# Kernel tuning notes

Hardware: AMD Instinct MI355X
Metric: run time of the kernel (lower is better)

The kernel has to match this reference:

```python
"""Hybrid chunk-causal streaming-encoder layer (DEPTH layers, here 1).

Per layer (Conformer macaron around a Griffin-style gated parallel mixer):
  x = x + 1/2 * SwiGLU(RMSNorm(x))
  h = RMSNorm(x)
  [A | B | C] = h @ W_in (single combined projection, columns partitioned by head group)
    A: differential attention, 4 heads, rotary, QK-norm, block-causal chunk mask
    B: chunked band attention (own chunk + 8 previous chunks), clipped relative-position bias, QK-norm
    C: cross-attention into 256 memory tokens, 4 heads, QK-norm
  y = sum_i sigmoid(h W_g + b_g)_i * (o_i W_branch_i);  x = x + y W_out
  x = x + 1/2 * SwiGLU(RMSNorm(x))
  x = RMSNorm(x)   (Conformer block-final norm)
Inputs: x (BATCH, SEQ, D_MODEL) f32, mem (BATCH, 256, D_MODEL) f32, per-layer parameters stacked on a leading DEPTH axis.
Output: (BATCH, SEQ, D_MODEL).
"""
import math
import jax, jax.numpy as jnp
from jax import lax
import numpy as np

D_MODEL = 1024
BATCH = 8
SEQ = 4096
DEPTH = 1

CHUNK = 64
Q_BLOCK = 128
N_MEM = 256
HEAD_DIM = 64
A_HEADS = 4
A_QK_DIM = HEAD_DIM
A_V_DIM = 2 * HEAD_DIM
B_HEADS = 8
B_DIM = HEAD_DIM
B_LEFT_CHUNKS = 8
B_BAND = B_LEFT_CHUNKS + 1
REL_CLIP = 128
C_HEADS = 4
C_DIM = 128
D_FF = 2816
ROPE_THETA = 10000.0
EPS = 1e-6
NEG = -1e30
N_BRANCH = 3

A_Q = A_HEADS * 2 * A_QK_DIM
A_V = A_HEADS * A_V_DIM
B_W = B_HEADS * B_DIM
C_W = C_HEADS * C_DIM
BRANCH_W = 512
IN_COLS = 2 * A_Q + A_V + 3 * B_W + C_W


def rmsnorm(x, g):
    xf = x.astype(jnp.float32)
    y = xf * lax.rsqrt(jnp.mean(xf * xf, axis=-1, keepdims=True) + EPS)
    return (y * g.astype(jnp.float32)).astype(x.dtype)


def rope(x):
    s, d = x.shape[1], x.shape[-1]
    half = d // 2
    inv = ROPE_THETA ** (-jnp.arange(half, dtype=jnp.float32) / half)
    ang = jnp.arange(s, dtype=jnp.float32)[:, None] * inv[None, :]
    shp = (1, s) + (1,) * (x.ndim - 3) + (half,)
    cos, sin = jnp.cos(ang).reshape(shp), jnp.sin(ang).reshape(shp)
    xf = x.astype(jnp.float32)
    x1, x2 = xf[..., :half], xf[..., half:]
    return jnp.concatenate([x1 * cos - x2 * sin, x2 * cos + x1 * sin], axis=-1).astype(x.dtype)


def swiglu(h, wg, wu, wd):
    return (jax.nn.silu(h @ wg) * (h @ wu)) @ wd


def diff_attention(q, k, v, lam, lambda_init, sub_gain):
    b, s, h = q.shape[0], q.shape[1], q.shape[2]
    scale = A_QK_DIM ** -0.5
    chunk_id = jnp.arange(s) // CHUNK
    outs = []
    for i in range(s // Q_BLOCK):
        q0, q1 = i * Q_BLOCK, (i + 1) * Q_BLOCK
        kb, vb = k[:, :q1], v[:, :q1]
        sc = jnp.einsum('bqhcd,bkhcd->bhcqk', q[:, q0:q1], kb).astype(jnp.float32) * scale
        mask = chunk_id[q0:q1, None] >= chunk_id[None, :q1]
        sc = jnp.where(mask[None, None, None], sc, NEG)
        p = jax.nn.softmax(sc, axis=-1)
        a = p[:, :, 0] - lam * p[:, :, 1]
        outs.append(jnp.einsum('bhqk,bkhd->bqhd', a.astype(v.dtype), vb))
    o = jnp.concatenate(outs, axis=1)
    o = rmsnorm(o, sub_gain) * (1.0 - lambda_init)
    return o.reshape(b, s, h * A_V_DIM)


def chunk_band_attention(q, k, v, rel_table):
    b, s, h, d = q.shape
    nc = s // CHUNK
    scale = d ** -0.5
    qc = q.reshape(b, nc, CHUNK, h, d)
    pad = ((0, 0), (B_LEFT_CHUNKS, 0), (0, 0), (0, 0), (0, 0))
    kp = jnp.pad(k.reshape(b, nc, CHUNK, h, d), pad)
    vp = jnp.pad(v.reshape(b, nc, CHUNK, h, d), pad)
    band_idx = jnp.arange(nc)[:, None] + jnp.arange(B_BAND)[None, :]
    kb = kp[:, band_idx].reshape(b, nc, B_BAND * CHUNK, h, d)
    vb = vp[:, band_idx].reshape(b, nc, B_BAND * CHUNK, h, d)
    sc = jnp.einsum('bcqhd,bckhd->bchqk', qc, kb).astype(jnp.float32) * scale
    qpos = jnp.arange(CHUNK) + B_LEFT_CHUNKS * CHUNK
    kpos = jnp.arange(B_BAND * CHUNK)
    rel = jnp.clip(qpos[:, None] - kpos[None, :], -REL_CLIP, REL_CLIP) + REL_CLIP
    sc = sc + rel_table.astype(jnp.float32)[:, rel][None, None]
    valid = jnp.repeat(band_idx >= B_LEFT_CHUNKS, CHUNK, axis=1)
    sc = jnp.where(valid[None, :, None, None, :], sc, NEG)
    p = jax.nn.softmax(sc, axis=-1)
    o = jnp.einsum('bchqk,bckhd->bcqhd', p.astype(v.dtype), vb)
    return o.reshape(b, s, h * d)


def memory_attention(q, mk, mv):
    b, s, h, d = q.shape
    sc = jnp.einsum('bshd,bmhd->bhsm', q, mk).astype(jnp.float32) * (d ** -0.5)
    p = jax.nn.softmax(sc, axis=-1)
    return jnp.einsum('bhsm,bmhd->bshd', p.astype(mv.dtype), mv).reshape(b, s, h * d)


def setup_inputs(seed: int = 0) -> dict:
    key = jax.random.key(seed)
    ks = iter(jax.random.split(key, 40))
    L, D, F = DEPTH, D_MODEL, D_FF

    def w(shape, fan_in):
        return jax.random.normal(next(ks), shape, jnp.float32) * (fan_in ** -0.5)

    def gain(shape):
        return 1.0 + 0.01 * jax.random.normal(next(ks), shape, jnp.float32)

    def small(shape, s):
        return s * jax.random.normal(next(ks), shape, jnp.float32)

    return {
        "x": jax.random.normal(next(ks), (BATCH, SEQ, D), jnp.float32),
        "mem": jax.random.normal(next(ks), (BATCH, N_MEM, D), jnp.float32),
        "ffn1_norm": gain((L, D)),
        "ffn1_wg": w((L, D, F), D),
        "ffn1_wu": w((L, D, F), D),
        "ffn1_wd": w((L, F, D), F),
        "mix_norm": gain((L, D)),
        "w_in": w((L, D, IN_COLS), D),
        "a_q_norm": gain((L, A_QK_DIM)),
        "a_k_norm": gain((L, A_QK_DIM)),
        "a_lambda": small((L, 4, A_QK_DIM), 0.1),
        "a_sub_norm": gain((L, A_V_DIM)),
        "b_q_norm": gain((L, B_DIM)),
        "b_k_norm": gain((L, B_DIM)),
        "b_rel_bias": small((L, B_HEADS, 2 * REL_CLIP + 1), 0.1),
        "mem_norm": gain((L, D)),
        "w_mem_kv": w((L, D, 2 * C_W), D),
        "c_q_norm": gain((L, C_DIM)),
        "c_k_norm": gain((L, C_DIM)),
        "w_gate": w((L, D, N_BRANCH * D), D),
        "b_gate": small((L, N_BRANCH * D), 0.01),
        "w_branch": w((L, N_BRANCH, BRANCH_W, D), BRANCH_W),
        "w_out": w((L, D, D), D),
        "ffn2_norm": gain((L, D)),
        "ffn2_wg": w((L, D, F), D),
        "ffn2_wu": w((L, D, F), D),
        "ffn2_wd": w((L, F, D), F),
        "final_norm": gain((L, D)),
    }


def reference(x, mem, ffn1_norm, ffn1_wg, ffn1_wu, ffn1_wd, mix_norm, w_in,
              a_q_norm, a_k_norm, a_lambda, a_sub_norm, b_q_norm, b_k_norm, b_rel_bias,
              mem_norm, w_mem_kv, c_q_norm, c_k_norm, w_gate, b_gate, w_branch, w_out,
              ffn2_norm, ffn2_wg, ffn2_wu, ffn2_wd, final_norm):
    b, s, d = x.shape
    m = mem.shape[1]
    split_at = list(np.cumsum([A_Q, A_Q, A_V, B_W, B_W, B_W]))
    for l in range(DEPTH):
        x = x + 0.5 * swiglu(rmsnorm(x, ffn1_norm[l]), ffn1_wg[l], ffn1_wu[l], ffn1_wd[l])

        h = rmsnorm(x, mix_norm[l])
        proj = h @ w_in[l]
        aq, ak, av, bq, bk, bv, cq = jnp.split(proj, [int(i) for i in split_at], axis=-1)

        lambda_init = 0.8 - 0.6 * math.exp(-0.3 * l)
        lp = a_lambda[l].astype(jnp.float32)
        lam = jnp.exp(jnp.sum(lp[0] * lp[1])) - jnp.exp(jnp.sum(lp[2] * lp[3])) + lambda_init
        aq = rope(rmsnorm(aq.reshape(b, s, A_HEADS, 2, A_QK_DIM), a_q_norm[l]))
        ak = rope(rmsnorm(ak.reshape(b, s, A_HEADS, 2, A_QK_DIM), a_k_norm[l]))
        av = av.reshape(b, s, A_HEADS, A_V_DIM)
        o_a = diff_attention(aq, ak, av, lam, lambda_init, a_sub_norm[l])

        bq = rmsnorm(bq.reshape(b, s, B_HEADS, B_DIM), b_q_norm[l])
        bk = rmsnorm(bk.reshape(b, s, B_HEADS, B_DIM), b_k_norm[l])
        bv = bv.reshape(b, s, B_HEADS, B_DIM)
        o_b = chunk_band_attention(bq, bk, bv, b_rel_bias[l])

        mkv = rmsnorm(mem, mem_norm[l]) @ w_mem_kv[l]
        mk, mv = jnp.split(mkv, 2, axis=-1)
        mk = rmsnorm(mk.reshape(b, m, C_HEADS, C_DIM), c_k_norm[l])
        mv = mv.reshape(b, m, C_HEADS, C_DIM)
        cq = rmsnorm(cq.reshape(b, s, C_HEADS, C_DIM), c_q_norm[l])
        o_c = memory_attention(cq, mk, mv)

        gates = jax.nn.sigmoid(h @ w_gate[l] + b_gate[l]).reshape(b, s, N_BRANCH, d)
        branches = jnp.stack([o_a, o_b, o_c], axis=2)
        y = jnp.einsum('bsnc,ncd,bsnd->bsd', branches, w_branch[l], gates)
        x = x + y @ w_out[l]

        x = x + 0.5 * swiglu(rmsnorm(x, ffn2_norm[l]), ffn2_wg[l], ffn2_wu[l], ffn2_wd[l])
        x = rmsnorm(x, final_norm[l])
    return x
```

## Files before the change

### kernel.hip

```cpp
#include <hip/hip_runtime.h>
#include <cstdio>
#include <cstdint>
#include <cmath>
#include <type_traits>
namespace pg8 {
#define PG8_LAS __attribute__((address_space(3)))
typedef unsigned short bf16_t;
typedef short bf16x8 __attribute__((ext_vector_type(8)));
typedef float f32x4 __attribute__((ext_vector_type(4)));
typedef unsigned u32x4 __attribute__((ext_vector_type(4)));
constexpr int BM = 256, BK = 64, HALF = 128, HTB = HALF * BK * 2  , STAGE_BYTES = 8 * HTB, NXCD = 8;
#ifndef PG8_WGM
#define PG8_WGM 4
#endif
constexpr int WGM = PG8_WGM;

__host__ __device__ __forceinline__ int lds_byte(int r, int c) { const int st = (r >> 4) * 2 + (c >> 5), rr = r & 15, cc = c & 31, ob = rr * 64 + cc * 2; return st * 1024 + (ob ^ (((ob >> 9) & 1) << 5)); }
__host__ __device__ __forceinline__ void stage_rc(int b, int& R, int& C) { const int st = b / 1024, sb = b % 1024, swz = sb ^ (((sb >> 9) & 1) << 5); R = (st >> 1) * 16 + swz / 64; C = (st & 1) * 32 + (swz % 64) / 2; }
__host__ __device__ __forceinline__ int perm32(int rho) { const int n = rho >> 4, i = rho & 15; return 8 * (i >> 2) + 4 * n + (i & 3); }

struct Unit { int pm, pn; };
struct Gemm { const bf16_t* A; const bf16_t* Bt; int M, N, K; };

struct StaticOrder {
// ... 516 lines not shown
template <int NDK, int NDV, int KPB, int VPB, int MODE>
__device__ __forceinline__ void tile_compute(lcptr Kt, lcptr Vt, const bf16x8 (&qf)[NDK], f32x16 (&o)[NDV], float& mref, float& lrun, bool first,
                                             float rowscale, float cadd, const ALAS float* btab, int relbase, bool posbias, int lane, f32x16* cvec = nullptr) {
    const int r32 = lane & 31, hi = lane >> 5;
    lcptr kp = Kt + r32 * KPB + hi * 16;
    float c0 = -mref;
    if (MODE == 2) c0 = -mref * __builtin_amdgcn_rcpf(rowscale);
    if (MODE == 1) c0 = posbias ? -mref : cadd - mref;
    f32x16 p0, p1;
    if (MODE == 0) { p0 = *cvec; p1 = *cvec; }
    else {
#pragma unroll
        for (int r = 0; r < 16; ++r) { p0[r] = c0; p1[r] = c0; } }
#pragma unroll
    for (int d0 = 0; d0 < NDK; ++d0) {
        const bf16x8 a0 = *(const ALAS bf16x8*)(kp + d0 * 32), a1 = *(const ALAS bf16x8*)(kp + 32 * KPB + d0 * 32);
        p0 = ATT_MFMA(a0, qf[d0], p0); p1 = ATT_MFMA(a1, qf[d0], p1);
    }
    if (MODE == 2) {
#pragma unroll
        for (int r = 0; r < 16; ++r) { p0[r] *= rowscale; p1[r] *= rowscale; }
    }
    if (MODE == 1) {
        if (posbias) {
#pragma unroll
            for (int r = 0; r < 16; ++r) { const int kk = crow(r, hi); const int i0 = min(relbase - kk, 128) + 128, i1 = min(relbase - kk - 32, 128) + 128; p0[r] += btab[i0]; p1[r] += btab[i1]; }
        }
    }
    float ta = ATT_MX3(p0[0], p0[1], p1[0]), tb = ATT_MX3(p0[2], p0[3], p1[1]); ta = ATT_MX3(ta, p1[2], p1[3]);
#pragma unroll
    for (int r = 4; r < 16; r += 4) { ta = ATT_MX3(ta, p0[r], p0[r + 1]); tb = ATT_MX3(tb, p0[r + 2], p0[r + 3]); ta = ATT_MX3(ta, p1[r], p1[r + 1]); tb = ATT_MX3(tb, p1[r + 2], p1[r + 3]); }
    const float tm = xhalf_max(fmaxf(ta, tb));
    if (first || __builtin_amdgcn_ballot_w64(tm > THR) != 0ull) {
        const float d = first ? tm : fmaxf(tm, 0.f);
        mref += d;
        if (MODE == 0) {
#pragma unroll
            for (int r = 0; r < 16; ++r) (*cvec)[r] -= d; }
#pragma unroll
        for (int r = 0; r < 16; ++r) { p0[r] -= d; p1[r] -= d; }
        if (!first) { const float al = __builtin_amdgcn_exp2f(-d); lrun *= al;
#pragma unroll
            for (int dd = 0; dd < NDV; ++dd)
#pragma unroll
                for (int r = 0; r < 16; ++r) o[dd][r] *= al; }
    }
    float ls = 0.f;
#pragma unroll
    for (int r = 0; r < 16; ++r) { p0[r] = __builtin_amdgcn_exp2f(p0[r]); p1[r] = __builtin_amdgcn_exp2f(p1[r]); ls += p0[r] + p1[r]; }
    lrun += ls;
    bf16x8 pb[4];
#pragma unroll
    for (int ks = 0; ks < 4; ++ks) { u32x4 w;
        if (ks < 2) { const int b = 8 * (ks & 1); w.x = cvtpk(p0[b], p0[b + 1]); w.y = cvtpk(p0[b + 2], p0[b + 3]); w.z = cvtpk(p0[b + 4], p0[b + 5]); w.w = cvtpk(p0[b + 6], p0[b + 7]); }
        else { const int b = 8 * (ks & 1); w.x = cvtpk(p1[b], p1[b + 1]); w.y = cvtpk(p1[b + 2], p1[b + 3]); w.z = cvtpk(p1[b + 4], p1[b + 5]); w.w = cvtpk(p1[b + 6], p1[b + 7]); }
        pb[ks] = __builtin_bit_cast(bf16x8, w); }
    const int i16 = lane & 15, qq = i16 >> 2, pp = i16 & 3, blk = (lane >> 4) & 1;
    lcptr vp = Vt + (4 * hi + qq) * VPB + (16 * blk + 4 * pp) * 2;
#pragma unroll
    for (int d = 0; d < NDV; ++d)
#pragma unroll
        for (int ks = 0; ks < 4; ++ks) {
            const s16x4 lo = vtr(vp + ks * 16 * VPB + d * 64), h8 = vtr(vp + (ks * 16 + 8) * VPB + d * 64);
            const bf16x8 va = __builtin_shufflevector(lo, h8, 0, 1, 2, 3, 4, 5, 6, 7);
            o[d] = ATT_MFMA(va, pb[ks], o[d]);
        }
}

__device__ __forceinline__ void store_pair16(bf16_t* dst, int col, u32x2 a, u32x2 b, int hi) {
    auto rx = __builtin_amdgcn_permlane32_swap(a.x, b.x, false, false); auto ry = __builtin_amdgcn_permlane32_swap(a.y, b.y, false, false);
    u32x4 w; w.x = rx[0]; w.y = ry[0]; w.z = rx[1]; w.w = ry[1];
    *(u32x4*)(dst + col + 8 * hi) = w;
}
template <int NDV> __device__ __forceinline__ void store_o(const f32x16 (&o)[NDV], float inv, bf16_t* dst, int hi) {
#pragma unroll
    for (int d = 0; d < NDV; ++d)
#pragma unroll
        for (int g = 0; g < 4; g += 2) { u32x2 a, b;
            a.x = cvtpk(o[d][4 * g] * inv, o[d][4 * g + 1] * inv); a.y = cvtpk(o[d][4 * g + 2] * inv, o[d][4 * g + 3] * inv);
            b.x = cvtpk(o[d][4 * g + 4] * inv, o[d][4 * g + 5] * inv); b.y = cvtpk(o[d][4 * g + 6] * inv, o[d][4 * g + 7] * inv);
            store_pair16(dst, 32 * d + 8 * g, a, b, hi); }
}

template <int NQ> struct Pre { bf16x8 qf[NQ]; Stage<128, 128> st; };
__device__ __forceinline__ void preloadA(Pre<4>& P, int b, int h, int qb, const bf16_t* aq, const bf16_t* ak, const bf16_t* av, int tid) {
    asm volatile("" : "+v"(tid));
    const int lane = tid & 63, wave = __builtin_amdgcn_readfirstlane(tid >> 6), rb = wave & 3, comp = wave >> 2, r32 = lane & 31, hi = lane >> 5;
    const size_t rowbase = (size_t)b * 4096; const int q0 = qb * 128 + rb * 32;
#pragma unroll
    for (int d0 = 0; d0 < 4; ++d0) P.qf[d0] = *(const bf16x8*)(aq + (rowbase + q0 + r32) * 512 + h * 128 + comp * 64 + d0 * 16 + hi * 8);
    const int srow = tid >> 4, sch = tid & 15;
    stage_load<128, 128>(P.st, ak + rowbase * 512 + h * 128 + (size_t)srow * 512 + sch * 8, 512, av + rowbase * 512 + h * 128 + (size_t)srow * 512 + sch * 8, 512, 0);
}
__device__ __forceinline__ void unitA(int b, int h, int qb, const bf16_t* aq, const bf16_t* ak, const bf16_t* av, bf16_t* oa, const ALAS float* gsub, float lam, lptr lds, int tid,
                                      Pre<4>& P, bool has_next, int nb, int nh, int nqb) {
    typedef Geo<128, 128> G;
    asm volatile("" : "+v"(tid));
    const int lane = tid & 63, wave = __builtin_amdgcn_readfirstlane(tid >> 6), rb = wave & 3, comp = wave >> 2, r32 = lane & 31, hi = lane >> 5;
    const size_t rowbase = (size_t)b * 4096;
    const int q0 = qb * 128 + rb * 32;
    const bf16_t* Kg = ak + rowbase * 512 + h * 128; const bf16_t* Vg = av + rowbase * 512 + h * 128;
    bf16x8 (&qf)[4] = P.qf;
    f32x16 o[4];
#pragma unroll
    for (int d = 0; d < 4; ++d)
#pragma unroll
        for (int r = 0; r < 16; ++r) o[d][r] = 0.f;
    float mrun = 0.f, lrun = 0.f; bool first = true;
    f32x16 cv;
#pragma unroll
    for (int r = 0; r < 16; ++r) cv[r] = 0.f;
    const int nt = 2 * qb + 2, tlast = 2 * qb + (rb >> 1);
    Stage<128, 128>& st = P.st;
    const int srow = tid >> 4, sch = tid & 15;
    const bf16_t* kthr = Kg + (size_t)srow * 512 + sch * 8; const bf16_t* vthr = Vg + (size_t)srow * 512 + sch * 8;
    lptr kdst = lds + srow * G::KPB + sch * 16; lptr vdst = lds + G::KBYTES + srow * G::VPB + sch * 16;
    stage_write<128, 128>(st, kdst, vdst);
    if (nt > 1) stage_load<128, 128>(st, kthr, 512, vthr, 512, 1);
    ATT_BAR();
#pragma unroll 1
    for (int t = 0; t < nt; ++t) {
        const int bo = (t & 1) * G::BUF, bn = G::BUF - bo;
        lptr buf = lds + bo;
        if (t + 1 < nt) stage_write<128, 128>(st, kdst + bn, vdst + bn);
        if (t + 2 < nt) stage_load<128, 128>(st, kthr, 512, vthr, 512, t + 2);
        if (t <= tlast) { tile_compute<4, 4, G::KPB, G::VPB, 0>(buf + comp * 128, buf + G::KBYTES, qf, o, mrun, lrun, first, 1.f, 0.f, nullptr, 0, false, lane, &cv); first = false; }
        ATT_BAR();
    }
    if (has_next) preloadA(P, nb, nh, nqb, aq, ak, av, tid);
    const float inv = 1.0f / xhalf_sum(lrun);
    ALAS float* xch = (ALAS float*)lds + rb * 4096;
    if (comp == 1) {
        const float f = inv * lam;
#pragma unroll
        for (int d = 0; d < 4; ++d)
#pragma unroll
            for (int r = 0; r < 16; ++r) xch[(d * 16 + r) * 64 + lane] = o[d][r] * f;
    }
    ATT_BAR();
    if (comp == 0) {
        float ssq = 0.f;
#pragma unroll
        for (int d = 0; d < 4; ++d)
#pragma unroll
            for (int r = 0; r < 16; ++r) { const float v = o[d][r] * inv - xch[(d * 16 + r) * 64 + lane]; o[d][r] = v; ssq += v * v; }
        ssq = xhalf_sum(ssq);
        const float rn = __builtin_amdgcn_rsqf(ssq * (1.0f / 128.0f) + RMS_EPS) * 0.8f;
        bf16_t* dst = oa + (rowbase + q0 + r32) * 512 + h * 128;
#pragma unroll
        for (int d = 0; d < 4; ++d)
#pragma unroll
            for (int g = 0; g < 4; g += 2) { const f32x4 ga = *(const ALAS f32x4*)(gsub + 32 * d + 8 * g + 4 * hi), gb = *(const ALAS f32x4*)(gsub + 32 * d + 8 * g + 8 + 4 * hi);
                u32x2 a, b2;
                a.x = cvtpk(o[d][4 * g] * rn * ga[0], o[d][4 * g + 1] * rn * ga[1]); a.y = cvtpk(o[d][4 * g + 2] * rn * ga[2], o[d][4 * g + 3] * rn * ga[3]);
                b2.x = cvtpk(o[d][4 * g + 4] * rn * gb[0], o[d][4 * g + 5] * rn * gb[1]); b2.y = cvtpk(o[d][4 * g + 6] * rn * gb[2], o[d][4 * g + 7] * rn * gb[3]);
                store_pair16(dst, 32 * d + 8 * g, a, b2, hi); }
    }
    ATT_BAR();
}

__device__ __forceinline__ void setupB2(int hp, const float* relb, lptr lds, int tid) {
    ALAS float* btab2 = (ALAS float*)(lds + 2 * Geo<128, 128>::BUF);
    if (tid < 257) { btab2[tid] = relb[(2 * hp) * 257 + tid] * LOG2E; btab2[260 + tid] = relb[(2 * hp + 1) * 257 + tid] * LOG2E; }
}
__device__ __forceinline__ void preloadB2(Pre<4>& P, int b, int hp, int qb, const bf16_t* bq, const bf16_t* bk, const bf16_t* bv, int tid) {
    asm volatile("" : "+v"(tid));
    const int lane = tid & 63, wave = __builtin_amdgcn_readfirstlane(tid >> 6), rb = wave & 3, hh = wave >> 2, r32 = lane & 31, hi = lane >> 5, h = 2 * hp + hh;
    const size_t rowbase = (size_t)b * 4096; const int c0 = qb * 2, q0 = qb * 128 + rb * 32, j0 = c0 >= 8 ? 0 : 8 - c0;
#pragma unroll
    for (int d0 = 0; d0 < 4; ++d0) P.qf[d0] = *(const bf16x8*)(bq + (rowbase + q0 + r32) * 512 + h * 64 + d0 * 16 + hi * 8);
    const int srow = tid >> 4, sch = tid & 15; const size_t off = (rowbase + (size_t)(c0 - 8) * 64) * 512 + hp * 128 + (size_t)srow * 512 + sch * 8;
    stage_load<128, 128>(P.st, bk + off, 512, bv + off, 512, j0);
}
__device__ __forceinline__ void unitB2(int b, int hp, int qb, const bf16_t* bq, const bf16_t* bk, const bf16_t* bv, bf16_t* ob, const float* relb, lptr lds, int tid,
                                       Pre<4>& P, bool has_next, int nb, int nhp, int nqb) {
    typedef Geo<128, 128> G;
    asm volatile("" : "+v"(tid));
    const int lane = tid & 63, wave = __builtin_amdgcn_readfirstlane(tid >> 6), rb = wave & 3, hh = wave >> 2, r32 = lane & 31, hi = lane >> 5, wch = rb >> 1, h = 2 * hp + hh;
    const size_t rowbase = (size_t)b * 4096;
    const int c0 = qb * 2, q0 = qb * 128 + rb * 32;
    const ALAS float* btab = (const ALAS float*)(lds + 2 * G::BUF) + hh * 260;
    const bf16_t* Kg = bk + (rowbase + (size_t)(c0 - 8) * 64) * 512 + hp * 128; const bf16_t* Vg = bv + (rowbase + (size_t)(c0 - 8) * 64) * 512 + hp * 128;
    bf16x8 (&qf)[4] = P.qf;
    f32x16 o[2];
#pragma unroll
    for (int d = 0; d < 2; ++d)
#pragma unroll
        for (int r = 0; r < 16; ++r) o[d][r] = 0.f;
    float mrun = 0.f, lrun = 0.f; bool first = true;
    const int j0 = c0 >= 8 ? 0 : 8 - c0;
    const int qi = (rb & 1) * 32 + r32;
    Stage<128, 128>& st = P.st;
    const int srow = tid >> 4, sch = tid & 15;
    const bf16_t* kthr = Kg + (size_t)srow * 512 + sch * 8; const bf16_t* vthr = Vg + (size_t)srow * 512 + sch * 8;
    lptr kdst = lds + srow * G::KPB + sch * 16; lptr vdst = lds + G::KBYTES + srow * G::VPB + sch * 16;
    stage_write<128, 128>(st, kdst + (j0 & 1) * G::BUF, vdst + (j0 & 1) * G::BUF);
    if (j0 + 1 < 10) stage_load<128, 128>(st, kthr, 512, vthr, 512, j0 + 1);
    ATT_BAR();
#pragma unroll 1
    for (int t = j0; t < 10; ++t) {
        const int bo = (t & 1) * G::BUF, bn = G::BUF - bo;
        lptr buf = lds + bo;
        const int jb = t - wch;
        if (t + 1 < 10) stage_write<128, 128>(st, kdst + bn, vdst + bn);
        if (t + 2 < 10) stage_load<128, 128>(st, kthr, 512, vthr, 512, t + 2);
        if (jb >= 0 && jb <= 8) { tile_compute<4, 2, G::KPB, G::VPB, 1>(buf + hh * 128, buf + G::KBYTES + hh * 128, qf, o, mrun, lrun, first, 1.f, btab[256], btab, 64 * (8 - jb) + qi, jb >= 6, lane); first = false; }
        ATT_BAR();
    }
    if (has_next) preloadB2(P, nb, nhp, nqb, bq, bk, bv, tid);
    const float inv = 1.0f / xhalf_sum(lrun);
    store_o<2>(o, inv, ob + (rowbase + q0 + r32) * 512 + h * 64, hi);
// ... 414 lines not shown
        __syncthreads();
        if (threadIdx.x == 0) { (void)xb_add(&rbc[u.pm], 1u); XB_SPIN(xb_ld(&rbc[u.pm]) < 4u, bar); }
        __syncthreads();
        f32x4 gv[2][2];
#pragma unroll
        for (int bj = 0; bj < 2; ++bj)
#pragma unroll
            for (int n = 0; n < 2; ++n) gv[bj][n] = *(const f32x4*)(gain + col0 + bj * HALF + 4 * n);
        float sv[8];
#pragma unroll
        for (int j = 0; j < 8; ++j) sv[j] = __hip_atomic_load(ss + row0 + (j >> 2) * HALF + (j & 3) * 16, __ATOMIC_RELAXED, __HIP_MEMORY_SCOPE_AGENT);
#pragma unroll
        for (int ai = 0; ai < 2; ++ai) { u32x4 bb[4][2];
#pragma unroll
            for (int m = 0; m < 4; ++m)
#pragma unroll
                for (int bj = 0; bj < 2; ++bj) bb[m][bj] = *(const u32x4*)(base + (size_t)(row0 + ai * HALF + m * 16) * 1024 + col0 + bj * HALF);
#pragma unroll
            for (int m = 0; m < 4; ++m) { const size_t off = (size_t)(row0 + ai * HALF + m * 16) * 1024 + col0;
                const float r = __builtin_amdgcn_rsqf(sv[ai * 4 + m] * (1.0f / 1024.0f) + RMS_EPS);
#pragma unroll
                for (int bj = 0; bj < 2; ++bj) { f32x4 b0, b1; unpack8(bb[m][bj], b0, b1);
                    const f32x4 v0 = (b0 + acc[ai][bj][m][0] * alpha) * r * gv[bj][0], v1 = (b1 + acc[ai][bj][m][1] * alpha) * r * gv[bj][1];
                    *(f32x4*)(out + off + bj * HALF) = v0; *(f32x4*)(out + off + bj * HALF + 4) = v1; } }
            asm volatile("" ::: "memory"); }
    }
};
}
typedef LAS float* ALAS_F;
__global__ void __launch_bounds__(NWAVES * 64, 2) layer_fwd(Args args) {
    extern __shared__ __attribute__((aligned(16))) unsigned char lds[];
    Frame F;
    F.lds = (LAS unsigned char*)lds;
    F.MISC = (volatile LAS unsigned*)(F.lds + MISC_OFF);
    F.tid = threadIdx.x; F.wave = __builtin_amdgcn_readfirstlane(F.tid >> 6);
    F.G = gridDim.x; { const int bx = blockIdx.x; F.vcu = (F.G % 8 == 0) ? (bx % 8) * (F.G / 8) + bx / 8 : bx; }
    unsigned char* ws = args.ws;
    F.ctl = (gu32*)(ws + WS_CTL);
    for (int u = F.tid; u < (LDS_BYTES - LDSCTL_OFF) / 4; u += NWAVES * 64) ((LAS unsigned*)(F.lds + LDSCTL_OFF))[u] = 0u;
    __syncthreads();
    XcdBarrier bar; bar.bar = (unsigned*)(F.ctl + CW_BAR); bar.x = 0; bar.st = nullptr;
    if (N_LAUNCHES == 1) bar = xcd_barrier_post((unsigned*)(F.ctl + CW_BAR), F.MISC + 8);
#define GRID_BAR() do { if (N_LAUNCHES == 1) xcd_barrier(bar); } while (0)
    const int lo = args.ph_lo, hi = args.ph_hi;
#define IN(k) (lo <= (k) && (k) < hi)
#define BOTH(k) (IN(k) && IN((k) + 1))
    bf16* const W1UP = (bf16*)(ws + WS_W1UP); bf16* const W1DN = (bf16*)(ws + WS_W1DN); bf16* const W2UP = (bf16*)(ws + WS_W2UP); bf16* const W2DN = (bf16*)(ws + WS_W2DN);
    bf16* const WIN = (bf16*)(ws + WS_WIN); bf16* const WG = (bf16*)(ws + WS_WG); bf16* const WB = (bf16*)(ws + WS_WB); bf16* const WO = (bf16*)(ws + WS_WO); bf16* const WM = (bf16*)(ws + WS_WM);
    bf16* const B1 = (bf16*)(ws + WS_B1); bf16* const BIG = (bf16*)(ws + WS_BIG);
    float* const SS1 = (float*)(ws + WS_SS1); float* const SS2 = (float*)(ws + WS_SS2); float* const SS3 = (float*)(ws + WS_SS3);
    constexpr size_t SEC = (size_t)M * 512;
    const int cid = (int)blockIdx.x;

    if (IN(0)) { p0_prologue(F, args); if (BOTH(0)) GRID_BAR(); }

    if (IN(1)) {
        { pg8::Gemm g{B1, W1UP, M, 2 * FF, DM}; pg8::StaticOrder S; S.init(M, 2 * FF, F.G, cid);
          pg8::EpiUp E{(bf16*)(ws + WS_ACT1), FF, (const float*)(ws + WS_SS0)};
          pg8::gemm_phase<pg8::EpiUp, pg8::StaticOrder, true, true>(F.lds, g, S, E); }
        if (F.G != 256) { pg8::Gemm g{(const bf16*)(ws + WS_MEMN), WM, MMEM, DM, DM}; pg8::StaticOrder S; S.init(MMEM, DM, F.G, cid);
          pg8::EpiPlain<0> E{(bf16*)(ws + WS_MKV), 1024, nullptr, nullptr};
          pg8::gemm_phase<pg8::EpiPlain<0>, pg8::StaticOrder, true, true>(F.lds, g, S, E); }
        if (BOTH(1)) GRID_BAR();
    }

    if (IN(2)) {
        p2_mknorm(F, args);
        pg8::Gemm g{(const bf16*)(ws + WS_ACT1), W1DN, M, DM, FF}; pg8::StaticOrder S; S.init(M, DM, F.G, cid);
        pg8::EpiDown<true> E{B1, B1, SS1, 0.5f};
        pg8::gemm_phase<pg8::EpiDown<true>, pg8::StaticOrder, true, true>(F.lds, g, S, E);
        if (BOTH(2)) GRID_BAR();
    }

    if (IN(3)) {
        pg8::Gemm g{B1, WIN, M, INC, DM}; pg8::StaticOrder S; S.init(M, INC, F.G, cid);
        pg8::EpiProj E{BIG, SS1, (const float*)(ws + WS_MISC) + 64, (const float*)(ws + WS_COS), (const float*)(ws + WS_SIN)};
        pg8::gemm_phase<pg8::EpiProj, pg8::StaticOrder, true, true>(F.lds, g, S, E);
        if (BOTH(3)) GRID_BAR();
    }

    if (IN(4)) {
        bf16* aq = BIG; bf16* bq = BIG + SEC; bf16* cq = BIG + 2 * SEC; const bf16* ak = BIG + 3 * SEC; const bf16* av = BIG + 4 * SEC; const bf16* bk = BIG + 5 * SEC; const bf16* bv = BIG + 6 * SEC;
        const float lam = ((const float*)(ws + WS_MISC))[0];
#define A_DEC(u, B_, H_, Q_) const int v##B_ = (u) & 255, i##B_ = (u) >> 8, c##B_ = v##B_ & 31; const int B_ = v##B_ >> 5, H_ = i##B_ & 3, Q_ = (i##B_ & 1) ? 31 - c##B_ : c##B_
#define B_DEC(u, B_, H_, Q_) const int v##B_ = (u) & 255, i##B_ = (u) >> 8, bhp##B_ = v##B_ >> 3; const int B_ = bhp##B_ >> 2, H_ = bhp##B_ & 3, Q_ = (v##B_ & 7) * 4 + i##B_
        { att::Pre<4> P;
          { ALAS_F gsub = (ALAS_F)(F.lds + 2 * 37888 + 2080); if (F.tid < 128) gsub[F.tid] = args.in[11][F.tid];
            if (F.vcu < 1024) { A_DEC(F.vcu, b0, h0, q0); att::preloadA(P, b0, h0, q0, aq, ak, av, F.tid); }
            for (int u = F.vcu; u < 1024; u += F.G) { A_DEC(u, bc, hc, qc); A_DEC(u + F.G, bn, hn, qn);
                att::unitA(bc, hc, qc, aq, ak, av, aq, gsub, lam, F.lds, F.tid, P, u + F.G < 1024, bn, hn, qn); } }
          att::setupB2(((F.vcu & 255) >> 3) & 3, args.in[14], F.lds, F.tid);
          if (F.vcu < 1024) { B_DEC(F.vcu, b1, h1, q1); att::preloadB2(P, b1, h1, q1, bq, bk, bv, F.tid); }
          for (int u = F.vcu; u < 1024; u += F.G) { B_DEC(u, bc, hc, qc); B_DEC(u + F.G, bn, hn, qn);
              if (F.G != 256) { asm volatile("s_waitcnt lgkmcnt(0)" ::: "memory"); __builtin_amdgcn_s_barrier(); att::setupB2(hc, args.in[14], F.lds, F.tid); }
              att::unitB2(bc, hc, qc, bq, bk, bv, bq, args.in[14], F.lds, F.tid, P, u + F.G < 1024, bn, hn, qn); } }
#undef A_DEC
#undef B_DEC
        if (F.G == 256) { const int bh = F.vcu >> 3;
            att::stageC_all(bh >> 2, bh & 3, (const bf16*)(ws + WS_MKN), (const bf16*)(ws + WS_MKV), F.lds, F.tid);
            for (int i = 0; i < 2; ++i) att::unitC_res(bh >> 2, bh & 3, (F.vcu & 7) * 2 + i, cq, cq, F.lds, F.tid);
        } else
        for (int u = F.vcu; u < 512; u += F.G) { const int v = u & 255, i = u >> 8, bh = v >> 3, qb = (v & 7) * 2 + i;
            att::unitC(bh >> 2, bh & 3, qb, cq, (const bf16*)(ws + WS_MKN), (const bf16*)(ws + WS_MKV), cq, F.lds, F.tid); }
        if (BOTH(4)) GRID_BAR();
    }

    if (IN(5)) {
        pg8::GateBranchOrder S; S.init(F.G, cid, B1, WG, BIG, WB);
        unsigned char* scr = ws + WS_GBSCR + (size_t)blockIdx.x * (192 * 1024);
        pg8::EpiGB E{SS1, args.in[20], (bf16*)args.out, (pg8::u32x4*)scr, (pg8::u32x4*)(scr + 64 * 1024)};
        pg8::gemm_phase_vk<pg8::EpiGB, pg8::GateBranchOrder>(F.lds, S, E);
        if (BOTH(5)) GRID_BAR();
    }

    if (IN(6)) {
        pg8::Gemm g{(const bf16*)args.out, WO, M, DM, DM}; pg8::StaticOrder S; S.init(M, DM, F.G, cid);
        pg8::EpiDown<true> E{B1, (bf16*)(ws + WS_X2B), SS2, 1.0f};
        pg8::gemm_phase<pg8::EpiDown<true>, pg8::StaticOrder, true, true>(F.lds, g, S, E);
        if (BOTH(6)) GRID_BAR();
    }

    if (IN(7)) {
        pg8::Gemm g{(const bf16*)(ws + WS_X2B), W2UP, M, 2 * FF, DM}; pg8::StaticOrder S; S.init(M, 2 * FF, F.G, cid);
        pg8::EpiUp E{(bf16*)(ws + WS_ACT2), FF, SS2};
        pg8::gemm_phase<pg8::EpiUp, pg8::StaticOrder, true, true>(F.lds, g, S, E);
        if (BOTH(7)) GRID_BAR();
    }

    if (IN(8)) {
        pg8::Gemm g{(const bf16*)(ws + WS_ACT2), W2DN, M, DM, FF}; pg8::StaticOrder S; S.init(M, DM, F.G, cid);
        if (N_LAUNCHES == 1 && F.G == 256) {
            pg8::EpiFinal E{(const bf16*)(ws + WS_X2B), args.out, SS3, args.in[27], (unsigned*)(F.ctl + CW_RB), (unsigned*)(F.ctl + CW_BAR), 0.5f};
            pg8::gemm_phase<pg8::EpiFinal, pg8::StaticOrder, true, true>(F.lds, g, S, E);
            return;
        }
        pg8::EpiDown<true> E{(const bf16*)(ws + WS_X2B), (bf16*)(ws + WS_X3B), SS3, 0.5f};
        pg8::gemm_phase<pg8::EpiDown<true>, pg8::StaticOrder, true, true>(F.lds, g, S, E);
        if (BOTH(8)) GRID_BAR();
    }

    if (IN(9)) p9_final_norm(F, args);
#undef IN
#undef BOTH
#undef GRID_BAR
}

extern "C" void kernel_launch(void* const* d_in, const int* in_sizes, int n_in, void* d_out, int out_size, void* d_ws, size_t ws_size, hipStream_t stream) {
    static int grid = 0;
    if (grid == 0) {
        if (n_in != 28 || in_sizes[0] != M * DM || out_size != M * DM || ws_size < WS_END) { fprintf(stderr, "kernel_launch: unexpected shapes (n_in %d, in0 %d, out %d, ws %zu)\n", n_in, n_in > 0 ? in_sizes[0] : -1, out_size, ws_size); grid = -1; return; }
        int dev = 0, cus = 0, per_cu = 0;
        if (hipGetDevice(&dev) != hipSuccess || hipDeviceGetAttribute(&cus, hipDeviceAttributeMultiprocessorCount, dev) != hipSuccess) { grid = -1; return; }
        if (hipFuncSetAttribute((const void*)layer_fwd, hipFuncAttributeMaxDynamicSharedMemorySize, LDS_BYTES) != hipSuccess) { fprintf(stderr, "kernel_launch: hipFuncSetAttribute failed\n"); grid = -1; return; }
        if (hipOccupancyMaxActiveBlocksPerMultiprocessor(&per_cu, (const void*)layer_fwd, NWAVES * 64, LDS_BYTES) != hipSuccess || per_cu < 1) { fprintf(stderr, "kernel_launch: occupancy query says %d blocks per CU\n", per_cu); (void)hipGetLastError(); grid = -1; return; }
        grid = cus;
    }
    if (grid < 0) return;
    if (hipMemsetAsync((char*)d_ws + WS_CTL, 0, CTL_ZERO_BYTES, stream) != hipSuccess) return;
    Args a{};
    for (int i = 0; i < 28; ++i) a.in[i] = (const float*)d_in[i];
    a.out = (float*)d_out; a.ws = (unsigned char*)d_ws;
    for (int li = 0; li < N_LAUNCHES; ++li) {
        a.ph_lo = (N_LAUNCHES == 1) ? 0 : li; a.ph_hi = (N_LAUNCHES == 1) ? N_PHASES : li + 1; a.li = li;
        hipLaunchKernelGGL(layer_fwd, dim3(grid), dim3(NWAVES * 64), LDS_BYTES, stream, a);
        const hipError_t le = hipPeekAtLastError();
        if (le != hipSuccess) { fprintf(stderr, "kernel_launch: launch %d failed: %s\n", li, hipGetErrorName(le)); break; }
    }
}
```

Baseline: 1.960 ms.

## Software-pipeline diff-attention tiles by interleaving QK of next tile with PV of previous

Replaces the per-tile attention compute in the differential-attention unit with a skewed pipeline. Each step computes QK^T, softmax and exp for the current K tile while issuing the PV MFMAs for the previous tile, using a triple-buffered V region in LDS and scheduling barriers to fix the interleaving. It also switches to a lazy max-rescale that only rescales when the running max grows past a threshold, and changes the work-unit decode so query-block orders are mixed for load balance. This adds LDS footprint (the gsub offset moves) and a new prologue/epilogue, in exchange for hiding exp and LDS latency behind matrix ops.

```diff
diff --git a/kernel.hip b/kernel.hip
--- a/kernel.hip
+++ b/kernel.hip
@@ -622,6 +622,116 @@
             store_pair16(dst, 32 * d + 8 * g, a, b, hi); }
 }
 
+#define ATT_SBAR() __builtin_amdgcn_sched_barrier(0)
+#define ATT_PIN(x) asm volatile("" : "+v"(x))
+__device__ __forceinline__ void frontA(lcptr Kt, const bf16x8 (&qf)[4], bf16x8 (&pb)[4], float& mref, float& lrun, int lane) {
+    constexpr int KPB = Geo<128, 128>::KPB;
+    const int r32 = lane & 31, hi = lane >> 5;
+    lcptr kp = Kt + r32 * KPB + hi * 16;
+    f32x16 p0, p1;
+#pragma unroll
+    for (int r = 0; r < 16; ++r) { p0[r] = 0.f; p1[r] = 0.f; }
+#pragma unroll
+    for (int d0 = 0; d0 < 4; ++d0) { const bf16x8 a0 = *(const ALAS bf16x8*)(kp + d0 * 32), a1 = *(const ALAS bf16x8*)(kp + 32 * KPB + d0 * 32);
+        p0 = ATT_MFMA(a0, qf[d0], p0); p1 = ATT_MFMA(a1, qf[d0], p1); }
+    float ta = ATT_MX3(p0[0], p0[1], p1[0]), tb = ATT_MX3(p0[2], p0[3], p1[1]); ta = ATT_MX3(ta, p1[2], p1[3]);
+#pragma unroll
+    for (int r = 4; r < 16; r += 4) { ta = ATT_MX3(ta, p0[r], p0[r + 1]); tb = ATT_MX3(tb, p0[r + 2], p0[r + 3]); ta = ATT_MX3(ta, p1[r], p1[r + 1]); tb = ATT_MX3(tb, p1[r + 2], p1[r + 3]); }
+    const float tm = xhalf_max(fmaxf(ta, tb));
+    mref = tm;
+    float ls = 0.f;
+#pragma unroll
+    for (int r = 0; r < 16; ++r) { p0[r] = __builtin_amdgcn_exp2f(p0[r] - tm); p1[r] = __builtin_amdgcn_exp2f(p1[r] - tm); ls += p0[r] + p1[r]; }
+    lrun = ls;
+#pragma unroll
+    for (int ks = 0; ks < 4; ++ks) { u32x4 w; const int b = 8 * (ks & 1);
+        if (ks < 2) { w.x = cvtpk(p0[b], p0[b + 1]); w.y = cvtpk(p0[b + 2], p0[b + 3]); w.z = cvtpk(p0[b + 4], p0[b + 5]); w.w = cvtpk(p0[b + 6], p0[b + 7]); }
+        else { w.x = cvtpk(p1[b], p1[b + 1]); w.y = cvtpk(p1[b + 2], p1[b + 3]); w.z = cvtpk(p1[b + 4], p1[b + 5]); w.w = cvtpk(p1[b + 6], p1[b + 7]); }
+        pb[ks] = __builtin_bit_cast(bf16x8, w); }
+}
+__device__ __forceinline__ void pvA(lcptr Vt, const bf16x8 (&pb)[4], f32x16 (&o)[4], int lane) {
+    constexpr int VPB = Geo<128, 128>::VPB;
+    const int hi = lane >> 5, i16 = lane & 15, qq = i16 >> 2, pp = i16 & 3, blk = (lane >> 4) & 1;
+    lcptr vp = Vt + (4 * hi + qq) * VPB + (16 * blk + 4 * pp) * 2;
+#pragma unroll
+    for (int ks = 0; ks < 4; ++ks)
+#pragma unroll
+        for (int d = 0; d < 4; ++d) { const s16x4 lo = vtr(vp + ks * 16 * VPB + d * 64), h8 = vtr(vp + (ks * 16 + 8) * VPB + d * 64);
+            o[d] = ATT_MFMA(__builtin_shufflevector(lo, h8, 0, 1, 2, 3, 4, 5, 6, 7), pb[ks], o[d]); }
+}
+__device__ __forceinline__ void stepA_il(lcptr Kt, lcptr Vp, const bf16x8 (&qf)[4], f32x16 (&o)[4], bf16x8 (&pb)[4], float& mref, float& lrun, int lane) {
+    constexpr int KPB = Geo<128, 128>::KPB, VPB = Geo<128, 128>::VPB;
+    const int r32 = lane & 31, hi = lane >> 5, i16 = lane & 15, qq = i16 >> 2, pp = i16 & 3, blk = (lane >> 4) & 1;
+    lcptr kp = Kt + r32 * KPB + hi * 16;
+    lcptr vp = Vp + (4 * hi + qq) * VPB + (16 * blk + 4 * pp) * 2;
+#define ATT_VRD(dst, ks, d) do { const s16x4 lo_ = vtr(vp + (ks) * 16 * VPB + (d) * 64), h8_ = vtr(vp + ((ks) * 16 + 8) * VPB + (d) * 64); dst = __builtin_shufflevector(lo_, h8_, 0, 1, 2, 3, 4, 5, 6, 7); } while (0)
+    ATT_SBAR();
+    bf16x8 ka0, kb0, ka1, kb1, vf[4];
+    ka0 = *(const ALAS bf16x8*)(kp); kb0 = *(const ALAS bf16x8*)(kp + 32 * KPB);
+    ATT_SBAR();
+    f32x16 p0, p1, cv;
+#pragma unroll
+    for (int r = 0; r < 16; ++r) cv[r] = -mref;
+    ka1 = *(const ALAS bf16x8*)(kp + 32); kb1 = *(const ALAS bf16x8*)(kp + 32 * KPB + 32); ATT_SBAR();
+    p0 = ATT_MFMA(ka0, qf[0], cv); ATT_SBAR();
+    p1 = ATT_MFMA(kb0, qf[0], cv); ATT_SBAR();
+    ka0 = *(const ALAS bf16x8*)(kp + 64); kb0 = *(const ALAS bf16x8*)(kp + 32 * KPB + 64); ATT_SBAR();
+    p0 = ATT_MFMA(ka1, qf[1], p0); ATT_SBAR();
+    p1 = ATT_MFMA(kb1, qf[1], p1); ATT_SBAR();
+    ka1 = *(const ALAS bf16x8*)(kp + 96); kb1 = *(const ALAS bf16x8*)(kp + 32 * KPB + 96); ATT_SBAR();
+    p0 = ATT_MFMA(ka0, qf[2], p0); ATT_VRD(vf[0], 0, 0); ATT_SBAR();
+    p1 = ATT_MFMA(kb0, qf[2], p1); ATT_VRD(vf[1], 0, 1); ATT_SBAR();
+    p0 = ATT_MFMA(ka1, qf[3], p0); ATT_VRD(vf[2], 0, 2); ATT_SBAR();
+    p1 = ATT_MFMA(kb1, qf[3], p1); ATT_SBAR();
+    float al = 1.f; bool resc = false;
+    { float ta = ATT_MX3(p0[0], p0[1], p1[0]), tb = ATT_MX3(p0[2], p0[3], p1[1]); ta = ATT_MX3(ta, p1[2], p1[3]);
+#pragma unroll
+      for (int r = 4; r < 16; r += 4) { ta = ATT_MX3(ta, p0[r], p0[r + 1]); tb = ATT_MX3(tb, p0[r + 2], p0[r + 3]); ta = ATT_MX3(ta, p1[r], p1[r + 1]); tb = ATT_MX3(tb, p1[r + 2], p1[r + 3]); }
+      const float tm = xhalf_max(fmaxf(ta, tb));
+      if (__builtin_amdgcn_ballot_w64(tm > THR) != 0ull) { const float d = fmaxf(tm, 0.f); mref += d;
+#pragma unroll
+          for (int r = 0; r < 16; ++r) { p0[r] -= d; p1[r] -= d; }
+          al = __builtin_amdgcn_exp2f(-d); lrun *= al; resc = true; } }
+    ATT_SBAR();
+    float ls = 0.f; u32x4 n0 = __builtin_bit_cast(u32x4, pb[0]), n1 = __builtin_bit_cast(u32x4, pb[1]), n2 = __builtin_bit_cast(u32x4, pb[2]), n3 = __builtin_bit_cast(u32x4, pb[3]);
+#define ATT_PB(KS) __builtin_bit_cast(bf16x8, n##KS)
+#define ATT_PV(G, KS) o[(G) & 3] = ATT_MFMA(vf[(G) & 3], ATT_PB(KS), o[(G) & 3])
+#define ATT_VN(G) ATT_VRD(vf[((G) + 3) & 3], ((G) + 3) >> 2, ((G) + 3) & 3)
+#define ATT_EX2(P, B) P[B] = __builtin_amdgcn_exp2f(P[B]); P[(B) + 1] = __builtin_amdgcn_exp2f(P[(B) + 1]); ATT_PIN(P)
+#define ATT_FIN(W, C, P, B) W[C] = cvtpk(P[B], P[(B) + 1]); ls += P[B] + P[(B) + 1]; ATT_PIN(W); ATT_PIN(ls)
+    ATT_PV(0, 0);  ATT_EX2(p0, 0);                          ATT_VN(0);  ATT_SBAR();
+    ATT_PV(1, 0);  ATT_EX2(p0, 2);                          ATT_VN(1);  ATT_SBAR();
+    ATT_PV(2, 0);  ATT_EX2(p0, 4);                          ATT_VN(2);  ATT_SBAR();
+    ATT_PV(3, 0);  ATT_EX2(p0, 6);                          ATT_VN(3);  ATT_SBAR();
+    ATT_PV(4, 1);  ATT_EX2(p0, 8);  ATT_FIN(n0, 0, p0, 0);  ATT_VN(4);  ATT_SBAR();
+    ATT_PV(5, 1);  ATT_EX2(p0, 10); ATT_FIN(n0, 1, p0, 2);  ATT_VN(5);  ATT_SBAR();
+    ATT_PV(6, 1);  ATT_EX2(p0, 12); ATT_FIN(n0, 2, p0, 4);  ATT_VN(6);  ATT_SBAR();
+    ATT_PV(7, 1);  ATT_EX2(p0, 14); ATT_FIN(n0, 3, p0, 6);  ATT_VN(7);  ATT_SBAR();
+    ATT_PV(8, 2);  ATT_EX2(p1, 0);  ATT_FIN(n1, 0, p0, 8);  ATT_VN(8);  ATT_SBAR();
+    ATT_PV(9, 2);  ATT_EX2(p1, 2);  ATT_FIN(n1, 1, p0, 10); ATT_VN(9);  ATT_SBAR();
+    ATT_PV(10, 2); ATT_EX2(p1, 4);  ATT_FIN(n1, 2, p0, 12); ATT_VN(10); ATT_SBAR();
+    ATT_PV(11, 2); ATT_EX2(p1, 6);  ATT_FIN(n1, 3, p0, 14); ATT_VN(11); ATT_SBAR();
+    ATT_PV(12, 3); ATT_EX2(p1, 8);  ATT_FIN(n2, 0, p1, 0);  ATT_VN(12); ATT_SBAR();
+    ATT_PV(13, 3); ATT_EX2(p1, 10); ATT_FIN(n2, 1, p1, 2);  ATT_SBAR();
+    ATT_PV(14, 3); ATT_EX2(p1, 12); ATT_FIN(n2, 2, p1, 4);  ATT_SBAR();
+    ATT_PV(15, 3); ATT_EX2(p1, 14); ATT_FIN(n2, 3, p1, 6);  ATT_SBAR();
+    ATT_FIN(n3, 0, p1, 8); ATT_FIN(n3, 1, p1, 10); ATT_FIN(n3, 2, p1, 12); ATT_FIN(n3, 3, p1, 14);
+    ATT_SBAR();
+    lrun += ls;
+    pb[0] = ATT_PB(0); pb[1] = ATT_PB(1); pb[2] = ATT_PB(2); pb[3] = ATT_PB(3);
+    if (resc) {
+#pragma unroll
+        for (int dd = 0; dd < 4; ++dd)
+#pragma unroll
+            for (int r = 0; r < 16; ++r) o[dd][r] *= al; }
+#undef ATT_VRD
+#undef ATT_PV
+#undef ATT_PB
+#undef ATT_VN
+#undef ATT_EX2
+#undef ATT_FIN
+}
+
 template <int NQ> struct Pre { bf16x8 qf[NQ]; Stage<128, 128> st; };
 __device__ __forceinline__ void preloadA(Pre<4>& P, int b, int h, int qb, const bf16_t* aq, const bf16_t* ak, const bf16_t* av, int tid) {
     asm volatile("" : "+v"(tid));
@@ -646,27 +756,35 @@
     for (int d = 0; d < 4; ++d)
 #pragma unroll
         for (int r = 0; r < 16; ++r) o[d][r] = 0.f;
-    float mrun = 0.f, lrun = 0.f; bool first = true;
-    f32x16 cv;
-#pragma unroll
-    for (int r = 0; r < 16; ++r) cv[r] = 0.f;
+    float mrun = 0.f, lrun = 0.f;
     const int nt = 2 * qb + 2, tlast = 2 * qb + (rb >> 1);
+    constexpr int KB = G::KBYTES, VB = G::VBYTES, VOFF = 2 * KB;
     Stage<128, 128>& st = P.st;
     const int srow = tid >> 4, sch = tid & 15;
     const bf16_t* kthr = Kg + (size_t)srow * 512 + sch * 8; const bf16_t* vthr = Vg + (size_t)srow * 512 + sch * 8;
-    lptr kdst = lds + srow * G::KPB + sch * 16; lptr vdst = lds + G::KBYTES + srow * G::VPB + sch * 16;
+    lptr kdst = lds + srow * G::KPB + sch * 16; lptr vdst = lds + VOFF + srow * G::VPB + sch * 16;
     stage_write<128, 128>(st, kdst, vdst);
     if (nt > 1) stage_load<128, 128>(st, kthr, 512, vthr, 512, 1);
     ATT_BAR();
+    bf16x8 pb[4];
+    int vprev = 0, vcur = 0, vnext = VB;
+    stage_write<128, 128>(st, kdst + KB, vdst + vnext);
+    if (2 < nt) stage_load<128, 128>(st, kthr, 512, vthr, 512, 2);
+    frontA(lds + comp * 128, qf, pb, mrun, lrun, lane);
+    vprev = vcur; vcur = vnext; vnext = 2 * VB;
+    ATT_BAR();
 #pragma unroll 1
-    for (int t = 0; t < nt; ++t) {
-        const int bo = (t & 1) * G::BUF, bn = G::BUF - bo;
-        lptr buf = lds + bo;
-        if (t + 1 < nt) stage_write<128, 128>(st, kdst + bn, vdst + bn);
+    for (int t = 1; t < nt - 1; ++t) {
+        const int ko = (t & 1) * KB;
+        stage_write<128, 128>(st, kdst + (KB - ko), vdst + vnext);
         if (t + 2 < nt) stage_load<128, 128>(st, kthr, 512, vthr, 512, t + 2);
-        if (t <= tlast) { tile_compute<4, 4, G::KPB, G::VPB, 0>(buf + comp * 128, buf + G::KBYTES, qf, o, mrun, lrun, first, 1.f, 0.f, nullptr, 0, false, lane, &cv); first = false; }
+        stepA_il(lds + ko + comp * 128, lds + VOFF + vprev, qf, o, pb, mrun, lrun, lane);
+        vprev = vcur; vcur = vnext; vnext = (vnext == 2 * VB) ? 0 : vnext + VB;
         ATT_BAR();
     }
+    if (rb >> 1) { stepA_il(lds + KB + comp * 128, lds + VOFF + vprev, qf, o, pb, mrun, lrun, lane); pvA(lds + VOFF + vcur, pb, o, lane); }
+    else pvA(lds + VOFF + vprev, pb, o, lane);
+    ATT_BAR();
     if (has_next) preloadA(P, nb, nh, nqb, aq, ak, av, tid);
     const float inv = 1.0f / xhalf_sum(lrun);
     ALAS float* xch = (ALAS float*)lds + rb * 4096;
@@ -1247,10 +1365,10 @@
     if (IN(4)) {
         bf16* aq = BIG; bf16* bq = BIG + SEC; bf16* cq = BIG + 2 * SEC; const bf16* ak = BIG + 3 * SEC; const bf16* av = BIG + 4 * SEC; const bf16* bk = BIG + 5 * SEC; const bf16* bv = BIG + 6 * SEC;
         const float lam = ((const float*)(ws + WS_MISC))[0];
-#define A_DEC(u, B_, H_, Q_) const int v##B_ = (u) & 255, i##B_ = (u) >> 8, c##B_ = v##B_ & 31; const int B_ = v##B_ >> 5, H_ = i##B_ & 3, Q_ = (i##B_ & 1) ? 31 - c##B_ : c##B_
+#define A_DEC(u, B_, H_, Q_) const int v##B_ = (u) & 255, i##B_ = (u) >> 8, bh##B_ = v##B_ >> 3, s##B_ = v##B_ & 7; const int B_ = bh##B_ >> 2, H_ = bh##B_ & 3, Q_ = i##B_ == 0 ? s##B_ : i##B_ == 1 ? 15 - s##B_ : i##B_ == 2 ? 16 + s##B_ : 31 - s##B_
 #define B_DEC(u, B_, H_, Q_) const int v##B_ = (u) & 255, i##B_ = (u) >> 8, bhp##B_ = v##B_ >> 3; const int B_ = bhp##B_ >> 2, H_ = bhp##B_ & 3, Q_ = (v##B_ & 7) * 4 + i##B_
         { att::Pre<4> P;
-          { ALAS_F gsub = (ALAS_F)(F.lds + 2 * 37888 + 2080); if (F.tid < 128) gsub[F.tid] = args.in[11][F.tid];
+          { ALAS_F gsub = (ALAS_F)(F.lds + 98336); if (F.tid < 128) gsub[F.tid] = args.in[11][F.tid];
             if (F.vcu < 1024) { A_DEC(F.vcu, b0, h0, q0); att::preloadA(P, b0, h0, q0, aq, ak, av, F.tid); }
             for (int u = F.vcu; u < 1024; u += F.G) { A_DEC(u, bc, hc, qc); A_DEC(u + F.G, bn, hn, qn);
                 att::unitA(bc, hc, qc, aq, ak, av, aq, gsub, lam, F.lds, F.tid, P, u + F.G < 1024, bn, hn, qn); } }
```

Result: no change. 1.931 ms (-1.5%).
